# Performance work log

Measured on AMD Instinct MI355X. Metric: run time of the kernel, lower is better.

Reference implementation:

```python
import math
import jax, jax.numpy as jnp
from jax import lax
import numpy as np

D_MODEL = 1024
BATCH = 2
SEQ = 8192
DEPTH = 4
DEC_BATCH = 128
DEC_SEQ = 4
PAST_LEN = 8192

H_A = 4
DK_A = 32
DV_A = 64
RET_CHUNK = 128
RET_THETA = 10000.0
H_B = 8
KV_B = 2
G_B = H_B // KV_B
HD_B = 64
WINDOW = 128
ROPE_THETA = 500000.0
ROT_B = HD_B // 4
W_C = 256
POOL_WINDOWS = (2, 4, 8, 16)
N_POOL = 4
GC = W_C // N_POOL
POOL_HIST = 15
H_D = 4
DK_D = 64
DV_D = 64
HGRN_CHUNK = 16

W_A = H_A * DV_A
W_B = H_B * HD_B
W_D = H_D * DV_D
N_BRANCH = 4
BRANCH_WIDTHS = (W_A, W_B, W_C, W_D)
W_MIX = W_A + W_B + W_C + W_D
IN_WIDTHS = (
    H_A * DK_A, H_A * DK_A, W_A, W_A,
    H_B * HD_B, KV_B * HD_B, KV_B * HD_B, W_B,
    W_C, W_C,
    H_D * DK_D, H_D * DK_D, W_D, W_D,
    N_BRANCH * D_MODEL,
)
D_IN = sum(IN_WIDTHS)
EPS = 1e-6


def rms_norm(x, g=None):
    xf = x.astype(jnp.float32)
    y = xf * lax.rsqrt(jnp.mean(xf * xf, axis=-1, keepdims=True) + EPS)
    if g is not None:
        y = y * g.astype(jnp.float32)
    return y.astype(x.dtype)


def rope(x, pos, rot_dim, theta):
    half = rot_dim // 2
    inv = jnp.power(theta, -jnp.arange(half, dtype=jnp.float32) / half)
    ang = pos.astype(jnp.float32)[:, None] * inv[None, :]
    cos = jnp.cos(ang)[None, :, None, :]
    sin = jnp.sin(ang)[None, :, None, :]
    xf = x.astype(jnp.float32)
    x1 = xf[..., :half]
    x2 = xf[..., half:rot_dim]
    out = jnp.concatenate([x1 * cos - x2 * sin, x2 * cos + x1 * sin, xf[..., rot_dim:]], axis=-1)
    return out.astype(x.dtype)


def retention(q, k, v, s0):
    B, T, H, DK = q.shape
    DV = v.shape[-1]
    C = math.gcd(T, RET_CHUNK)
    n = T // C
    f32 = jnp.float32
    q = q.astype(f32).reshape(B, n, C, H, DK)
    k = k.astype(f32).reshape(B, n, C, H, DK)
    v = v.astype(f32).reshape(B, n, C, H, DV)
    lg = jnp.log1p(-jnp.power(2.0, -5.0 - jnp.arange(H, dtype=f32)))
    idx = jnp.arange(C, dtype=f32)
    rel = idx[:, None] - idx[None, :]
    dmask = jnp.where(rel[None] >= 0, jnp.exp(jnp.maximum(rel, 0.0)[None] * lg[:, None, None]), 0.0)
    scores = jnp.einsum('bnthd,bnshd->bnhts', q, k) * dmask[None, None]
    o = jnp.einsum('bnhts,bnshe->bnthe', scores, v)
    q_dec = q * jnp.exp((idx[:, None] + 1.0) * lg[None, :])[:, :, None]
    k_dec = k * jnp.exp((C - 1.0 - idx)[:, None] * lg[None, :])[:, :, None]
    kv = jnp.einsum('bnshd,bnshe->nbhde', k_dec, v)
    cdec = jnp.exp(C * lg)[None, :, None, None]

    def step(s, kv_n):
        return cdec * s + kv_n, s

    s_fin, s_starts = lax.scan(step, s0.astype(f32), kv)
    o = o + jnp.einsum('bnthd,nbhde->bnthe', q_dec, s_starts)
    return o.reshape(B, T, H, DV), s_fin


def hgrn2_scan(q, k, v, log_f, s0):
    B, T, H, DK = q.shape
    DV = v.shape[-1]
    C = math.gcd(T, HGRN_CHUNK)
    n = T // C
    f32 = jnp.float32
    q = q.astype(f32).reshape(B, n, C, H, DK)
    k = k.astype(f32).reshape(B, n, C, H, DK)
    v = v.astype(f32).reshape(B, n, C, H, DV)
    b = jnp.cumsum(log_f.astype(f32).reshape(B, n, C, H, DK), axis=2)
    causal = jnp.tril(jnp.ones((C, C), dtype=bool))
    diff = b[:, :, :, None] - b[:, :, None, :]
    w = jnp.exp(jnp.where(causal[None, None, :, :, None, None], diff, -jnp.inf))
    scores = jnp.einsum('bnthd,bntshd,bnshd->bnhts', q, w, k)
    o = jnp.einsum('bnhts,bnshe->bnthe', scores, v)
    b_last = b[:, :, -1]
    q_dec = q * jnp.exp(b)
    k_dec = k * jnp.exp(b_last[:, :, None] - b)
    kv = jnp.einsum('bnshd,bnshe->nbhde', k_dec, v)
    cdec = jnp.moveaxis(jnp.exp(b_last), 1, 0)[..., None]

    def step(s, xs):
        dec, kv_n = xs
        return dec * s + kv_n, s

    s_fin, s_starts = lax.scan(step, s0.astype(f32), (cdec, kv))
    o = o + jnp.einsum('bnthd,nbhde->bnthe', q_dec, s_starts)
    return o.reshape(B, T, H, DV), s_fin


def swa_sink_attention(q, k, v, k_buf, v_buf, sink, start):
    B, T = q.shape[:2]
    Bq = WINDOW if T % WINDOW == 0 else T
    nb = T // Bq
    L = WINDOW + Bq
    k_ext = jnp.concatenate([k_buf.astype(k.dtype), k], axis=1)
    v_ext = jnp.concatenate([v_buf.astype(v.dtype), v], axis=1)
    ctx = jnp.arange(nb)[:, None] * Bq + jnp.arange(L)[None, :]
    kb = k_ext[:, ctx].astype(jnp.float32)
    vb = v_ext[:, ctx].astype(jnp.float32)
    qb = q.astype(jnp.float32).reshape(B, nb, Bq, KV_B, G_B, HD_B)
    q_pos = start + jnp.arange(T).reshape(nb, Bq)
    k_pos = start - WINDOW + ctx
    dist = q_pos[:, :, None] - k_pos[:, None, :]
    mask = (dist >= 0) & (dist <= WINDOW) & (k_pos[:, None, :] >= 0)
    s = jnp.einsum('bnqkgd,bnlkd->bnkgql', qb, kb) * (HD_B ** -0.5)
    s = jnp.where(mask[None, :, None, None], s, -jnp.inf)
    sink_col = jnp.broadcast_to(sink.astype(jnp.float32).reshape(KV_B, G_B)[None, None, :, :, None, None],
                                s.shape[:-1] + (1,))
    p = jax.nn.softmax(jnp.concatenate([s, sink_col], axis=-1), axis=-1)[..., :-1]
    o = jnp.einsum('bnkgql,bnlkd->bnqkgd', p, vb)
    return o.reshape(B, T, H_B * HD_B), k_ext[:, -WINDOW:], v_ext[:, -WINDOW:]


def pool_mix(u, hist, w_pool, pool_scale, start):
    B, T, _ = u.shape
    ext_raw = jnp.concatenate([hist.astype(u.dtype), u], axis=1)
    ext = ext_raw.astype(jnp.float32)
    cs = jnp.concatenate([jnp.zeros((B, 1, W_C), jnp.float32), jnp.cumsum(ext, axis=1)], axis=1)
    end = cs[:, POOL_HIST + 1:]
    pos = start + jnp.arange(T)
    outs = []
    for g, w in enumerate(POOL_WINDOWS):
        sl = slice(g * GC, (g + 1) * GC)
        win = end[..., sl] - cs[:, POOL_HIST + 1 - w: POOL_HIST + 1 - w + T, sl]
        cnt = jnp.minimum(pos + 1, w).astype(jnp.float32)[None, :, None]
        outs.append(win / cnt)
    pooled = jnp.concatenate(outs, axis=-1) - u.astype(jnp.float32)
    mixed = jnp.einsum('btgc,gcd->btgd', pooled.reshape(B, T, N_POOL, GC),
                       w_pool.astype(jnp.float32)).reshape(B, T, W_C)
    return mixed * pool_scale.astype(jnp.float32), ext_raw[:, -POOL_HIST:]


def mixer_layer(x, start, s_ret, k_buf, v_buf, p_hist, s_hgrn, lb,
                w_in, w_branch, w_out, g_pre, g_post, sink, w_pool, pool_scale, g_hgrn):
    B, T, _ = x.shape
    dt = x.dtype
    h = rms_norm(x, g_pre)
    proj = h @ w_in
    split_idx = [int(i) for i in np.cumsum(IN_WIDTHS)[:-1]]
    (q_a, k_a, v_a, z_a, q_b, k_b, v_b, z_b, u_c, z_c,
     q_d, f_d, i_d, z_d, gl) = jnp.split(proj, split_idx, axis=-1)
    pos = start + jnp.arange(T)

    qa = rope(q_a.reshape(B, T, H_A, DK_A), pos, DK_A, RET_THETA)
    ka = rope(k_a.reshape(B, T, H_A, DK_A), pos, DK_A, RET_THETA) * (DK_A ** -0.5)
    o_a, s_ret_new = retention(qa, ka, v_a.reshape(B, T, H_A, DV_A), s_ret)
    y_a = (rms_norm(o_a).reshape(B, T, W_A) * jax.nn.silu(z_a.astype(jnp.float32))).astype(dt)

    qb = rope(q_b.reshape(B, T, H_B, HD_B), pos, ROT_B, ROPE_THETA)
    kb = rope(k_b.reshape(B, T, KV_B, HD_B), pos, ROT_B, ROPE_THETA)
    o_b, k_new, v_new = swa_sink_attention(qb, kb, v_b.reshape(B, T, KV_B, HD_B), k_buf, v_buf, sink, start)
    y_b = (o_b * jax.nn.silu(z_b.astype(jnp.float32))).astype(dt)

    o_c, p_new = pool_mix(u_c, p_hist, w_pool, pool_scale, start)
    y_c = (o_c * jax.nn.silu(z_c.astype(jnp.float32))).astype(dt)

    f = lb + (1.0 - lb) * jax.nn.sigmoid(f_d.astype(jnp.float32))
    o_d, s_hgrn_new = hgrn2_scan(jax.nn.silu(q_d.astype(jnp.float32)).reshape(B, T, H_D, DK_D),
                                 (1.0 - f).reshape(B, T, H_D, DK_D),
                                 i_d.reshape(B, T, H_D, DV_D),
                                 jnp.log(f).reshape(B, T, H_D, DK_D), s_hgrn)
    y_d = (rms_norm(o_d, g_hgrn.reshape(H_D, DV_D)).reshape(B, T, W_D)
           * jax.nn.silu(z_d.astype(jnp.float32))).astype(dt)

    gates = jax.nn.sigmoid(gl.reshape(B, T, N_BRANCH, D_MODEL))
    ys = (y_a, y_b, y_c, y_d)
    off = 0
    merged = None
    for i in range(N_BRANCH):
        wd = BRANCH_WIDTHS[i]
        term = gates[:, :, i] * (ys[i] @ w_branch[off:off + wd])
        merged = term if merged is None else merged + term
        off += wd
    out = merged @ w_out
    x_new = x + rms_norm(out, g_post)
    return (x_new, s_ret_new.astype(dt), k_new.astype(dt), v_new.astype(dt),
            p_new.astype(dt), s_hgrn_new.astype(dt))


def trunk(x, start, s_ret, k_buf, v_buf, p_hist, s_hgrn, lb,
          w_in, w_branch, w_out, g_pre, g_post, attn_sink, w_pool, pool_scale, g_hgrn):
    acc = ([], [], [], [], [])
    for l in range(DEPTH):
        x, *st = mixer_layer(x, start, s_ret[l], k_buf[l], v_buf[l], p_hist[l], s_hgrn[l], lb[l],
                             w_in[l], w_branch[l], w_out[l], g_pre[l], g_post[l], attn_sink[l],
                             w_pool[l], pool_scale[l], g_hgrn[l])
        for a, s in zip(acc, st):
            a.append(s)
    return (x, jnp.stack(acc[0]), jnp.stack(acc[1]), jnp.stack(acc[2]),
            jnp.stack(acc[3]), jnp.stack(acc[4]))


def setup_inputs(seed: int = 0) -> dict:
    key = jax.random.key(seed)
    ks = jax.random.split(key, 17)

    def nrm(k, shape, s):
        return jax.random.normal(k, shape, jnp.float32) * s

    return {
        "x_prompt": nrm(ks[0], (BATCH, SEQ, D_MODEL), 1.0),
        "x_sample": nrm(ks[1], (DEC_BATCH, DEC_SEQ, D_MODEL), 1.0),
        "state_ret": nrm(ks[2], (DEPTH, DEC_BATCH, H_A, DK_A, DV_A), 0.5),
        "cache_swa_k": nrm(ks[3], (DEPTH, DEC_BATCH, WINDOW, KV_B, HD_B), 1.0),
        "cache_swa_v": nrm(ks[4], (DEPTH, DEC_BATCH, WINDOW, KV_B, HD_B), 1.0),
        "state_pool": nrm(ks[5], (DEPTH, DEC_BATCH, POOL_HIST, W_C), 1.0),
        "state_hgrn": nrm(ks[6], (DEPTH, DEC_BATCH, H_D, DK_D, DV_D), 0.5),
        "w_in": nrm(ks[7], (DEPTH, D_MODEL, D_IN), D_MODEL ** -0.5),
        "w_branch": nrm(ks[8], (DEPTH, W_MIX, D_MODEL), (W_MIX // N_BRANCH) ** -0.5),
        "w_out": nrm(ks[9], (DEPTH, D_MODEL, D_MODEL), D_MODEL ** -0.5),
        "g_pre": 1.0 + nrm(ks[10], (DEPTH, D_MODEL), 0.1),
        "g_post": 1.0 + nrm(ks[11], (DEPTH, D_MODEL), 0.1),
        "attn_sink": nrm(ks[12], (DEPTH, H_B), 0.5),
        "w_pool": nrm(ks[13], (DEPTH, N_POOL, GC, GC), GC ** -0.5),
        "pool_scale": 1.0 + nrm(ks[14], (DEPTH, W_C), 0.1),
        "g_hgrn": 1.0 + nrm(ks[15], (DEPTH, W_D), 0.1),
        "lower_bounds": nrm(ks[16], (DEPTH, H_D * DK_D), 0.1),
    }


def reference(x_prompt, x_sample, state_ret, cache_swa_k, cache_swa_v, state_pool, state_hgrn,
              w_in, w_branch, w_out, g_pre, g_post, attn_sink, w_pool, pool_scale, g_hgrn,
              lower_bounds):
    lb = jnp.cumsum(jax.nn.softmax(lower_bounds.astype(jnp.float32), axis=0), axis=0)
    lb = lb - lb[0]
# ... rest of the reference not shown
```

## Files before the change

### kernel.hip

```cpp
#include <hip/hip_runtime.h>
#include <hip/hip_cooperative_groups.h>
#include <cstdio>
#include <cstdint>
#include <cmath>
namespace cg = cooperative_groups;

#define LAS __attribute__((address_space(3)))
typedef unsigned short bf16_t;
typedef short bf16x8 __attribute__((ext_vector_type(8)));
typedef float f32x4 __attribute__((ext_vector_type(4)));
typedef unsigned u32x4 __attribute__((ext_vector_type(4)));

constexpr int M_TOT = 16896, M_P = 16384, DM = 1024, DIN = 7680, NPROJ = 3584, NGATE = 4096, WMIX = 1280;
constexpr int C_QA = 0, C_KA = 128, C_VA = 256, C_ZA = 512, C_QB = 768, C_KB = 1280, C_VB = 1408, C_ZB = 1536, C_UC = 2048, C_ZC = 2304,
              C_QD = 2560, C_FD = 2816, C_ID = 3072, C_ZD = 3328;
constexpr int Y_A = 0, Y_B = 256, Y_C = 768, Y_D = 1024;
constexpr size_t O_YP = 0, O_YS = 16777216, O_RETP = 17301504, O_KP = 17367040, O_VP = 17498112, O_POOLP = 17629184, O_HGRNP = 17659904,
                 O_RETS = 17790976, O_KS = 21985280, O_VS = 30373888, O_POOLS = 38762496, O_HGRNS = 40728576, O_END = 49117184;
constexpr float EPS = 1e-6f;
constexpr int NPOS = 8196;

constexpr size_t MiB = 1u << 20;
constexpr size_t WS_ROPEA = 1 * MiB;
constexpr size_t WS_ROPEB = 3 * MiB;
// ... 22 lines not shown
    int ph_lo, ph_hi, coop, pad;
};

__device__ __forceinline__ float bf2f(bf16_t v) { return __uint_as_float(((unsigned)v) << 16); }
__device__ __forceinline__ bf16_t f2bf(float f) { unsigned u = __float_as_uint(f); return (bf16_t)((u + 0x7fffu + ((u >> 16) & 1u)) >> 16); }
__device__ __forceinline__ unsigned pk2(float lo, float hi) { return (unsigned)f2bf(lo) | ((unsigned)f2bf(hi) << 16); }
__device__ __forceinline__ float lo16(unsigned u) { return __uint_as_float(u << 16); }
__device__ __forceinline__ float hi16(unsigned u) { return __uint_as_float(u & 0xffff0000u); }
__device__ __forceinline__ float sigmoid_(float x) { return 1.f / (1.f + __expf(-x)); }
__device__ __forceinline__ float silu_(float x) { return x / (1.f + __expf(-x)); }
__device__ __forceinline__ float wave_sum(float v) {
    v += __shfl_xor(v, 32); v += __shfl_xor(v, 16); v += __shfl_xor(v, 8); v += __shfl_xor(v, 4); v += __shfl_xor(v, 2); v += __shfl_xor(v, 1); return v;
}
__device__ __forceinline__ float quad16_sum(float v) { v += __shfl_xor(v, 8); v += __shfl_xor(v, 4); v += __shfl_xor(v, 2); v += __shfl_xor(v, 1); return v; }
__device__ __forceinline__ float quad16_max(float v) { v = fmaxf(v, __shfl_xor(v, 8)); v = fmaxf(v, __shfl_xor(v, 4)); v = fmaxf(v, __shfl_xor(v, 2)); v = fmaxf(v, __shfl_xor(v, 1)); return v; }
__device__ __forceinline__ f32x4 mfma16(bf16x8 a, bf16x8 b, f32x4 c) { return __builtin_amdgcn_mfma_f32_16x16x32_bf16(a, b, c, 0, 0, 0); }
__device__ __forceinline__ f32x4 mma_tile(const bf16_t* As, int lda, const bf16_t* Bs, int ldb, int K, f32x4 acc, int lane) {
    const bf16_t* ap = As + (lane & 15) * lda + (lane >> 4) * 8;
    const bf16_t* bp = Bs + (lane & 15) * ldb + (lane >> 4) * 8;
    for (int k = 0; k < K; k += 32) acc = mfma16(*(const bf16x8*)(ap + k), *(const bf16x8*)(bp + k), acc);
    return acc;
}

namespace pg8 {
constexpr int BM = 256, BK = 64, HALF = 128, HTB = HALF * BK * 2, STAGE_BYTES = 8 * HTB, NXCD = 8, WGM = 8;
__host__ __device__ __forceinline__ int lds_byte(int r, int c) { const int st = (r >> 4) * 2 + (c >> 5), rr = r & 15, cc = c & 31, ob = rr * 64 + cc * 2; return st * 1024 + (ob ^ (((ob >> 9) & 1) << 5)); }
__host__ __device__ __forceinline__ void stage_rc(int b, int& R, int& C) { const int st = b / 1024, sb = b % 1024, swz = sb ^ (((sb >> 9) & 1) << 5); R = (st >> 1) * 16 + swz / 64; C = (st & 1) * 32 + (swz % 64) / 2; }
__host__ __device__ __forceinline__ int perm32(int rho) { const int n = rho >> 4, i = rho & 15; return 8 * (i >> 2) + 4 * n + (i & 3); }

struct Unit { int pm, pn, k0, nt, br; };
struct Gemm { const bf16_t* A; const bf16_t* Bt; int lda, ldb; };

struct StaticOrder {
    int nM, nN, nwg, G, c, nt;
    __device__ void init(int M, int N, int K, int G_, int c_) { nM = M / BM; nN = N / BM; nwg = nM * nN; G = G_; c = c_; nt = K / BK; }
    __device__ bool next(int i, Unit& u) const {
        const long L = (long)i * G + c; if (L >= nwg) return false;
        int wgid = (int)L; { const int q = nwg / NXCD, r = nwg % NXCD, xcd = wgid % NXCD, off = wgid / NXCD; wgid = (xcd < r ? xcd * (q + 1) : r * (q + 1) + (xcd - r) * q) + off; }
        const int nig = WGM * nN, gid = wgid / nig, fm = gid * WGM, gsz = (nM - fm) < WGM ? (nM - fm) : WGM;
        u.pm = fm + ((wgid % nig) % gsz); u.pn = (wgid % nig) / gsz; u.k0 = 0; u.nt = nt; u.br = 0; return true;
    }
};
struct TileOrder {
    int ntiles, G, c, nt;
    __device__ bool next(int i, Unit& u) const { const int t = i * G + c; if (t >= ntiles) return false; u.pm = t >> 2; u.pn = t & 3; u.k0 = 0; u.nt = nt; u.br = 0; return true; }
};
// ... 58 lines not shown
        } else {
#pragma unroll
            for (int ai = 0; ai < 2; ++ai)
#pragma unroll
                for (int mp = 0; mp < 2; ++mp) {
                    u32x4 g[2][2];
#pragma unroll
                    for (int mm = 0; mm < 2; ++mm)
#pragma unroll
                        for (int bj = 0; bj < 2; ++bj) g[mm][bj] = *(const u32x4*)(gbase + (size_t)(ai * HALF + (mp * 2 + mm) * 16) * NGATE + bj * HALF);
#pragma unroll
                    for (int mm = 0; mm < 2; ++mm)
#pragma unroll
                        for (int bj = 0; bj < 2; ++bj) { const int m = mp * 2 + mm;
                            f32x4 v0 = acc[ai][bj][m][0], v1 = acc[ai][bj][m][1]; scale8(v0, v1, g[mm][bj]);
                            u32x4 w; w.x = pk2(v0[0], v0[1]); w.y = pk2(v0[2], v0[3]); w.z = pk2(v1[0], v1[1]); w.w = pk2(v1[2], v1[3]);
                            *(u32x4*)(mb + (size_t)(row0 + ai * HALF + m * 16) * DM + col0 + bj * HALF) = w; }
                }
        }
    }
};
struct EpiF32 {
    static __device__ __forceinline__ bool reset(const Unit&) { return true; }
    float* o;
    __device__ __forceinline__ void operator()(f32x4 (&acc)[2][2][4][2], const Unit& u, int wr, int wc, int fr, int fq) const {
        const int row0 = u.pm * BM + wr * 64 + fr, col0 = u.pn * BM + wc * 32 + 8 * fq;
#pragma unroll
        for (int ai = 0; ai < 2; ++ai)
#pragma unroll
            for (int m = 0; m < 4; ++m) { float* rowp = o + (size_t)(row0 + ai * HALF + m * 16) * DM + col0;
#pragma unroll
                for (int bj = 0; bj < 2; ++bj) { *(f32x4*)(rowp + bj * HALF) = acc[ai][bj][m][0]; *(f32x4*)(rowp + bj * HALF + 4) = acc[ai][bj][m][1]; } }
    }
};

template <class Epi, class Sched>
__device__ __forceinline__ void gemm_phase(LAS unsigned char* lds, const Gemm g, const Sched& S, const Epi& E, const int tid) {
    const int wid = __builtin_amdgcn_readfirstlane(tid >> 6), lane = tid & 63, wr = wid >> 2, wc = wid & 3, fr = lane & 15, fq = lane >> 4;
    unsigned voffA[2], voffB[2];
#pragma unroll
    for (int i = 0; i < 2; ++i) { int R, C; stage_rc(tid * 16 + i * 8192, R, C); const int Rb = (R & ~31) + perm32(R & 31);
        voffA[i] = (unsigned)(R * g.lda + C) * 2u; voffB[i] = (unsigned)(Rb * g.ldb + C) * 2u; }
    const size_t kstep = (size_t)(BK * 2);
    const size_t hstepA = (size_t)HALF * g.lda * 2, hstepB = (size_t)HALF * g.ldb * 2;
    const size_t tstepA = 2 * hstepA, tstepB = 2 * hstepB;
    const unsigned ldsw = (unsigned)wid * 1024u;
    const int aoff = lds_byte(wr * 64 + fr, fq * 8), boff = lds_byte(wc * 32 + fr, fq * 8);
#define PG8_SA(b, h) (((b) * 2 + (h)) * HTB)
#define PG8_SB(b, h) ((4 + (b) * 2 + (h)) * HTB)
#define PG8_STAGE(bufoff, gbase, voff) do { _Pragma("unroll") for (int _i = 0; _i < 2; ++_i) \
        __builtin_amdgcn_global_load_lds((const unsigned*)((const char*)(gbase) + (voff)[_i]), (LAS unsigned*)(lds + (bufoff) + ldsw + _i * 8192), 16, 0, 0); } while (0)
#define PG8_LDA(dst, b, h) do { _Pragma("unroll") for (int m = 0; m < 4; ++m) _Pragma("unroll") for (int k = 0; k < 2; ++k) dst[m][k] = *(const LAS bf16x8*)(lds + PG8_SA(b, h) + aoff + m * 2048 + k * 1024); } while (0)
#define PG8_LDB(dst, b, h) do { _Pragma("unroll") for (int n = 0; n < 2; ++n) _Pragma("unroll") for (int k = 0; k < 2; ++k) dst[n][k] = *(const LAS bf16x8*)(lds + PG8_SB(b, h) + boff + n * 2048 + k * 1024); } while (0)
#define PG8_MMA(ai, bj, At, Bt) do { __builtin_amdgcn_s_setprio(1); _Pragma("unroll") for (int m = 0; m < 4; ++m) _Pragma("unroll") for (int n = 0; n < 2; ++n) _Pragma("unroll") for (int k = 0; k < 2; ++k) \
        acc[ai][bj][m][n] = __builtin_amdgcn_mfma_f32_16x16x32_bf16(Bt[n][k], At[m][k], acc[ai][bj][m][n], 0, 0, 0); __builtin_amdgcn_s_setprio(0); } while (0)
// ... 177 lines not shown
    for (int i = gt; i < NPOS * 24; i += gn) {
        int pos, f; double inv;
        if (i < NPOS * 16) { pos = i >> 4; f = i & 15; inv = P.invA[f]; } else { const int k = i - NPOS * 16; pos = k >> 3; f = k & 7; inv = P.invB[f]; }
        double r = (double)pos * inv * INV_2PI; r -= floor(r);
        const float a = (float)(r * TWO_PI);
        const float cs = cosf(a), sn = sinf(a);
        if (i < NPOS * 16) { C.ropeAc[i] = cs; C.ropeAs[i] = sn; } else { C.ropeBc[i - NPOS * 16] = cs; C.ropeBs[i - NPOS * 16] = sn; }
    }
    for (int c = gt; c < 256; c += gn) {
        const float v0 = P.lower_bounds[c], v1 = P.lower_bounds[256 + c], v2 = P.lower_bounds[512 + c], v3 = P.lower_bounds[768 + c];
        const float m = fmaxf(fmaxf(v0, v1), fmaxf(v2, v3));
        const float e0 = expf(v0 - m), e1 = expf(v1 - m), e2 = expf(v2 - m), e3 = expf(v3 - m), inv = 1.f / (e0 + e1 + e2 + e3);
        C.lbt[c] = 0.f; C.lbt[256 + c] = e1 * inv; C.lbt[512 + c] = (e1 + e2) * inv; C.lbt[768 + c] = (e1 + e2 + e3) * inv;
    }
}

__device__ __forceinline__ void attn_prompt_unit(const Params& P, Ctx& C, int l, int b, int qb, int kvh, unsigned char* lds) {
    const int tid = C.tid, lane = C.lane, w = C.w, fr = lane & 15, fq = lane >> 4;
    bf16_t* Ks = (bf16_t*)lds;
    bf16_t* Vt = (bf16_t*)(lds + 36864);
    bf16_t* Ps = (bf16_t*)(lds + 36864 + 35840) + w * (16 * 168);
    const int t0 = qb * 128; const size_t R0 = (size_t)b * 8192 + t0;
    const bool last = (qb == 63);
    for (int i = tid; i < 256 * 7; i += NTHREADS) {
        const int kk = i / 7, task = i - kk * 7, tk = t0 - 128 + kk;
        bf16_t* dst = Ks + kk * 72;
        if (tk < 0) { const u32x4 z = {0u, 0u, 0u, 0u}; if (task == 0) { *(u32x4*)dst = z; *(u32x4*)(dst + 8) = z; } else *(u32x4*)(dst + (task + 1) * 8) = z; }
        else {
            const bf16_t* src = C.proj + (size_t)(b * 8192 + tk) * NPROJ + C_KB + kvh * 64;
            float* kp = P.out + O_KP + ((((size_t)l * 2 + b) * 128 + (kk - 128)) * 2 + kvh) * 64;
            if (task == 0) {
                const u32x4 a = *(const u32x4*)src, bb = *(const u32x4*)(src + 8);
                const float4 c0 = *(const float4*)(C.ropeBc + tk * 8), c1 = *(const float4*)(C.ropeBc + tk * 8 + 4), s0 = *(const float4*)(C.ropeBs + tk * 8), s1 = *(const float4*)(C.ropeBs + tk * 8 + 4);
                const float x1[8] = {lo16(a.x), hi16(a.x), lo16(a.y), hi16(a.y), lo16(a.z), hi16(a.z), lo16(a.w), hi16(a.w)};
                const float x2[8] = {lo16(bb.x), hi16(bb.x), lo16(bb.y), hi16(bb.y), lo16(bb.z), hi16(bb.z), lo16(bb.w), hi16(bb.w)};
                const float cs[8] = {c0.x, c0.y, c0.z, c0.w, c1.x, c1.y, c1.z, c1.w}, sn[8] = {s0.x, s0.y, s0.z, s0.w, s1.x, s1.y, s1.z, s1.w};
                float r1[8], r2[8];
#pragma unroll
                for (int j = 0; j < 8; ++j) { r1[j] = x1[j] * cs[j] - x2[j] * sn[j]; r2[j] = x2[j] * cs[j] + x1[j] * sn[j]; }
                u32x4 o1, o2; o1.x = pk2(r1[0], r1[1]); o1.y = pk2(r1[2], r1[3]); o1.z = pk2(r1[4], r1[5]); o1.w = pk2(r1[6], r1[7]);
                o2.x = pk2(r2[0], r2[1]); o2.y = pk2(r2[2], r2[3]); o2.z = pk2(r2[4], r2[5]); o2.w = pk2(r2[6], r2[7]);
                *(u32x4*)dst = o1; *(u32x4*)(dst + 8) = o2;
                if (last && kk >= 128) {
#pragma unroll
                    for (int j = 0; j < 8; ++j) { kp[j] = r1[j]; kp[8 + j] = r2[j]; } }
            } else {
                const int c = task + 1; const u32x4 a = *(const u32x4*)(src + c * 8); *(u32x4*)(dst + c * 8) = a;
                if (last && kk >= 128) { float* o = kp + c * 8; o[0] = lo16(a.x); o[1] = hi16(a.x); o[2] = lo16(a.y); o[3] = hi16(a.y); o[4] = lo16(a.z); o[5] = hi16(a.z); o[6] = lo16(a.w); o[7] = hi16(a.w); }
            }
        }
    }
    for (int i = tid; i < 256 * 8; i += NTHREADS) {
        const int kk = i & 255, c = i >> 8, tk = t0 - 128 + kk;
        u32x4 a = {0u, 0u, 0u, 0u};
        if (tk >= 0) a = *(const u32x4*)(C.proj + (size_t)(b * 8192 + tk) * NPROJ + C_VB + kvh * 64 + c * 8);
        bf16_t* d = Vt + (c * 8) * 280 + kk;
        d[0] = (bf16_t)(a.x & 0xffff); d[280] = (bf16_t)(a.x >> 16); d[560] = (bf16_t)(a.y & 0xffff); d[840] = (bf16_t)(a.y >> 16);
        d[1120] = (bf16_t)(a.z & 0xffff); d[1400] = (bf16_t)(a.z >> 16); d[1680] = (bf16_t)(a.w & 0xffff); d[1960] = (bf16_t)(a.w >> 16);
        if (last && kk >= 128) { float* o = P.out + O_VP + ((((size_t)l * 2 + b) * 128 + (kk - 128)) * 2 + kvh) * 64 + c * 8;
            o[0] = lo16(a.x); o[1] = hi16(a.x); o[2] = lo16(a.y); o[3] = hi16(a.y); o[4] = lo16(a.z); o[5] = hi16(a.z); o[6] = lo16(a.w); o[7] = hi16(a.w); }
    }
    for (int i = tid; i < 64 * 24; i += NTHREADS) Vt[(i / 24) * 280 + 256 + (i % 24)] = 0;
    for (int i = lane; i < 16 * 16; i += 64) Ps[(i >> 4) * 168 + 144 + (i & 15)] = 0;
    __syncthreads();
    const int tq = t0 + w * 16 + fr;
    for (int g = 0; g < 4; ++g) {
        const int h = kvh * 4 + g;
        const bf16_t* qsrc = C.proj + (R0 + w * 16 + fr) * NPROJ + C_QB + h * 64;
        u32x4 q0 = *(const u32x4*)(qsrc + fq * 8); const u32x4 q1 = *(const u32x4*)(qsrc + 32 + fq * 8);
        if (fq < 2) {
            const u32x4 qp = *(const u32x4*)(qsrc + (fq ^ 1) * 8);
            const float4 c0 = *(const float4*)(C.ropeBc + tq * 8), c1 = *(const float4*)(C.ropeBc + tq * 8 + 4), s0 = *(const float4*)(C.ropeBs + tq * 8), s1 = *(const float4*)(C.ropeBs + tq * 8 + 4);
            const float sg = fq == 0 ? -1.f : 1.f;
            const float own[8] = {lo16(q0.x), hi16(q0.x), lo16(q0.y), hi16(q0.y), lo16(q0.z), hi16(q0.z), lo16(q0.w), hi16(q0.w)};
            const float par[8] = {lo16(qp.x), hi16(qp.x), lo16(qp.y), hi16(qp.y), lo16(qp.z), hi16(qp.z), lo16(qp.w), hi16(qp.w)};
            const float cs[8] = {c0.x, c0.y, c0.z, c0.w, c1.x, c1.y, c1.z, c1.w}, sn[8] = {s0.x, s0.y, s0.z, s0.w, s1.x, s1.y, s1.z, s1.w};
            float r[8];
#pragma unroll
            for (int j = 0; j < 8; ++j) r[j] = own[j] * cs[j] + sg * par[j] * sn[j];
            q0.x = pk2(r[0], r[1]); q0.y = pk2(r[2], r[3]); q0.z = pk2(r[4], r[5]); q0.w = pk2(r[6], r[7]);
        }
        const bf16x8 qa0 = __builtin_bit_cast(bf16x8, q0), qa1 = __builtin_bit_cast(bf16x8, q1);
        f32x4 S[9];
#pragma unroll
        for (int jt = 0; jt < 9; ++jt) {
            const bf16_t* kp = Ks + ((w + jt) * 16 + fr) * 72 + fq * 8;
            f32x4 a = {0.f, 0.f, 0.f, 0.f};
            a = mfma16(qa0, *(const bf16x8*)kp, a); a = mfma16(qa1, *(const bf16x8*)(kp + 32), a);
// ... 55 lines not shown
    { const int c = tid & 255, rh = tid >> 8, g = c >> 6, wn = 2 << g;
      for (int r = rh * 32; r < rh * 32 + 32; ++r) {
          float s = 0.f; for (int j = 0; j < wn; ++j) s += bf2f(U[(r + 15 - j) * 256 + c]);
          const int pos = t0 + r; const float cnt = (float)(pos + 1 < wn ? pos + 1 : wn);
          const float u = bf2f(U[(r + 15) * 256 + c]);
          A[r * 264 + c] = f2bf(s / cnt - u);
          if (t0 == 8128 && r >= 49) P.out[O_POOLP + (((size_t)l * 2 + b) * 15 + (r - 49)) * 256 + c] = u;
      } }
    __syncthreads();
    for (int tl = w; tl < 64; tl += 8) { const int rt = tl >> 4, ct = tl & 15, g = ct >> 2;
        f32x4 acc = {0.f, 0.f, 0.f, 0.f};
        acc = mma_tile(A + rt * 16 * 264 + g * 64, 264, Wt + (g * 64 + (ct & 3) * 16) * 72, 72, 64, acc, lane);
        const int c = ct * 16 + fr; const float sc = P.pool_scale[l * 256 + c];
        float zz[4];
#pragma unroll
        for (int j = 0; j < 4; ++j) zz[j] = bf2f(C.proj[(R0 + rt * 16 + fq * 4 + j) * NPROJ + C_ZC + c]);
#pragma unroll
        for (int j = 0; j < 4; ++j) { const size_t row = R0 + rt * 16 + fq * 4 + j;
            C.y[row * WMIX + Y_C + c] = f2bf(acc[j] * sc * silu_(zz[j])); }
    }
    __syncthreads();
}

__device__ __forceinline__ void unpack8(const u32x4 a, float (&x)[8]) { x[0] = lo16(a.x); x[1] = hi16(a.x); x[2] = lo16(a.y); x[3] = hi16(a.y); x[4] = lo16(a.z); x[5] = hi16(a.z); x[6] = lo16(a.w); x[7] = hi16(a.w); }
__device__ __forceinline__ u32x4 pack8(const float (&x)[8]) { u32x4 w; w.x = pk2(x[0], x[1]); w.y = pk2(x[2], x[3]); w.z = pk2(x[4], x[5]); w.w = pk2(x[6], x[7]); return w; }
template <bool IS_D, bool KV>
__device__ __forceinline__ void lin_chunk(const Params& P, Ctx& C, int l, int b, int n, unsigned char* lds) {
    const int lane = C.lane, w = C.w, fr = lane & 15, fq = lane >> 4;
    constexpr int DK = IS_D ? 64 : 32, NCG = DK / 8, HPR = KV ? 4 : 2;
    constexpr int SLOT = KV ? 18432 : 53248, VP = KV ? 72 : 136;
    const size_t R0 = (size_t)b * 8192 + n * 64;
    const bf16_t* prow = C.proj + (R0 + lane) * NPROJ;
    for (int h0 = 0; h0 < 4; h0 += HPR) {
        for (int task = w; task < HPR * NCG; task += 8) {
            const int hh = task / NCG, cg = task % NCG, h = h0 + hh, d0 = cg * 8;
            unsigned char* slot = lds + hh * SLOT;
            float q[8], k[8], Bt[8], Bm[8], Bl[8];
            if (IS_D) {
                float qv[8], fv[8]; unpack8(*(const u32x4*)(prow + C_QD + h * 64 + d0), qv); unpack8(*(const u32x4*)(prow + C_FD + h * 64 + d0), fv);
                const float4 l0 = *(const float4*)(C.lbt + l * 256 + h * 64 + d0), l1 = *(const float4*)(C.lbt + l * 256 + h * 64 + d0 + 4);
                const float lb[8] = {l0.x, l0.y, l0.z, l0.w, l1.x, l1.y, l1.z, l1.w};
#pragma unroll
                for (int j = 0; j < 8; ++j) { const float f = lb[j] + (1.f - lb[j]) * sigmoid_(fv[j]); q[j] = silu_(qv[j]); k[j] = 1.f - f;
                    float v = __logf(f);
#pragma unroll
                    for (int off = 1; off < 64; off <<= 1) { const float u = __shfl_up(v, off); if (lane >= off) v += u; }
                    Bt[j] = v; Bm[j] = __shfl(v, 31); Bl[j] = __shfl(v, 63); }
                if (KV && lane == 63) {
#pragma unroll
                    for (int j = 0; j < 8; ++j) C.decd[(size_t)(b * 128 + n) * 256 + h * 64 + d0 + j] = __expf(Bl[j]); }
            } else {
                const float lg = log1pf(-exp2f(-5.f - (float)h));
                const int i0 = d0 & 15, pos = n * 64 + lane;
                float q1[8], q2[8], k1[8], k2[8];
                unpack8(*(const u32x4*)(prow + C_QA + h * 32 + i0), q1); unpack8(*(const u32x4*)(prow + C_QA + h * 32 + 16 + i0), q2);
                unpack8(*(const u32x4*)(prow + C_KA + h * 32 + i0), k1); unpack8(*(const u32x4*)(prow + C_KA + h * 32 + 16 + i0), k2);
                const float4 c0 = *(const float4*)(C.ropeAc + pos * 16 + i0), c1 = *(const float4*)(C.ropeAc + pos * 16 + i0 + 4), s0 = *(const float4*)(C.ropeAs + pos * 16 + i0), s1 = *(const float4*)(C.ropeAs + pos * 16 + i0 + 4);
                const float cs[8] = {c0.x, c0.y, c0.z, c0.w, c1.x, c1.y, c1.z, c1.w}, sn[8] = {s0.x, s0.y, s0.z, s0.w, s1.x, s1.y, s1.z, s1.w};
#pragma unroll
                for (int j = 0; j < 8; ++j) {
                    q[j] = d0 < 16 ? q1[j] * cs[j] - q2[j] * sn[j] : q2[j] * cs[j] + q1[j] * sn[j];
                    k[j] = (d0 < 16 ? k1[j] * cs[j] - k2[j] * sn[j] : k2[j] * cs[j] + k1[j] * sn[j]) * 0.17677669529663687f;
                    Bt[j] = (float)(lane + 1) * lg; Bm[j] = 32.f * lg; Bl[j] = 64.f * lg; }
            }
            if (!KV) {
                bf16_t* Qh = (bf16_t*)slot; bf16_t* Kh = (bf16_t*)(slot + 9216); bf16_t* PQ = (bf16_t*)(slot + 18432);
                float a[8], c[8], e[8];
#pragma unroll
                for (int j = 0; j < 8; ++j) { a[j] = q[j] * __expf(Bt[j] - Bm[j]); c[j] = k[j] * __expf(Bm[j] - Bt[j]); e[j] = q[j] * __expf(Bt[j]); }
                *(u32x4*)(Qh + lane * 72 + d0) = pack8(a); *(u32x4*)(Kh + lane * 72 + d0) = pack8(c); *(u32x4*)(PQ + lane * 136 + 64 + d0) = pack8(e);
            } else {
                bf16_t* KdT = (bf16_t*)slot;
#pragma unroll
                for (int j = 0; j < 8; ++j) KdT[(d0 + j) * 72 + lane] = f2bf(k[j] * __expf(Bl[j] - Bt[j]));
            }
        }
        for (int task = w; task < HPR * 8; task += 8) {
            const int hh = task >> 3, e0 = (task & 7) * 8, h = h0 + hh;
            bf16_t* VS = (bf16_t*)(lds + hh * SLOT + (KV ? 9216 : 35840));
            const u32x4 v = *(const u32x4*)(prow + (IS_D ? C_ID : C_VA) + h * 64 + e0);
            bf16_t* d = VS + e0 * VP + lane;
            d[0] = (bf16_t)(v.x & 0xffff); d[VP] = (bf16_t)(v.x >> 16); d[2 * VP] = (bf16_t)(v.y & 0xffff); d[3 * VP] = (bf16_t)(v.y >> 16);
            d[4 * VP] = (bf16_t)(v.z & 0xffff); d[5 * VP] = (bf16_t)(v.z >> 16); d[6 * VP] = (bf16_t)(v.w & 0xffff); d[7 * VP] = (bf16_t)(v.w >> 16);
            if (!KV && lane < DK) {
                const float* sp = (IS_D ? C.kvd : C.kva) + ((size_t)(b * 128 + n) * 4 + h) * (DK * 64) + lane * 64 + e0;
                const float4 s0 = *(const float4*)sp, s1 = *(const float4*)(sp + 4);
                bf16_t* ds = VS + e0 * VP + 64 + lane;
                ds[0] = f2bf(s0.x); ds[VP] = f2bf(s0.y); ds[2 * VP] = f2bf(s0.z); ds[3 * VP] = f2bf(s0.w); ds[4 * VP] = f2bf(s1.x); ds[5 * VP] = f2bf(s1.y); ds[6 * VP] = f2bf(s1.z); ds[7 * VP] = f2bf(s1.w);
            }
        }
        __syncthreads();
        if (KV) {
            constexpr int TPH = (DK / 16) * 4;
            for (int tl = w; tl < 4 * TPH; tl += 8) { const int hh = tl / TPH, r = tl % TPH, dt = r >> 2, et = r & 3, h = h0 + hh;
                const bf16_t* KdT = (const bf16_t*)(lds + hh * SLOT); const bf16_t* VT = (const bf16_t*)(lds + hh * SLOT + 9216);
                f32x4 acc = {0.f, 0.f, 0.f, 0.f};
                acc = mma_tile(KdT + dt * 16 * 72, 72, VT + et * 16 * 72, 72, 64, acc, lane);
                float* kvbase = (IS_D ? C.kvd : C.kva) + ((size_t)(b * 128 + n) * 4 + h) * (DK * 64);
#pragma unroll
                for (int j = 0; j < 4; ++j) kvbase[(dt * 16 + fq * 4 + j) * 64 + et * 16 + fr] = acc[j]; }
// ... 188 lines not shown
    for (int br = 0; br < 4; ++br)
#pragma unroll
        for (int j = 0; j < 4; ++j) gv[br][j] = bf2f(C.gates[(size_t)(r0 + fq * 4 + j) * NGATE + br * 1024 + c0 + fr]);
#pragma unroll
    for (int br = 0; br < 4; ++br) {
        const int k0 = br == 0 ? 0 : (br == 1 ? 256 : (br == 2 ? 768 : 1024)), k1 = br == 0 ? 256 : (br == 1 ? 768 : (br == 2 ? 1024 : 1280));
#pragma unroll 8
        for (int k = k0; k < k1; k += 32) acc = mfma16(*(const bf16x8*)(A + k), *(const bf16x8*)(B + k), acc);
#pragma unroll
        for (int j = 0; j < 4; ++j) { float sc = gv[br][j]; if (br < 3) sc *= __builtin_amdgcn_rcpf(gv[br + 1][j]); acc[j] *= sc; }
    }
#pragma unroll
    for (int j = 0; j < 4; ++j) C.mb[(size_t)(r0 + fq * 4 + j) * DM + c0 + fr] = f2bf(acc[j]);
}
__device__ __forceinline__ void sample_out_tile(Ctx& C, int l, int tile) {
    const int lane = C.lane, w = C.w, fr = lane & 15, fq = lane >> 4;
    const int r0 = M_P + (tile >> 4) * 32 + (w >> 2) * 16, c0 = (tile & 15) * 64 + (w & 3) * 16;
    const bf16_t* A = C.mb + (size_t)(r0 + fr) * DM + fq * 8;
    const bf16_t* B = C.wout + (size_t)l * DM * DM + (size_t)(c0 + fr) * DM + fq * 8;
    f32x4 acc = {0.f, 0.f, 0.f, 0.f};
#pragma unroll 8
    for (int k = 0; k < DM; k += 32) acc = mfma16(*(const bf16x8*)(A + k), *(const bf16x8*)(B + k), acc);
#pragma unroll
    for (int j = 0; j < 4; ++j) C.of[(size_t)(r0 + fq * 4 + j) * DM + c0 + fr] = acc[j];
}

__device__ __forceinline__ void phase_scan(const Params& P, Ctx& C, int l) {
    for (int g = C.bx * NTHREADS + C.tid; g < 49152; g += C.G * NTHREADS) {
        const bool isA = g < 16384;
        const int gg = isA ? g : g - 16384;
        const int b = isA ? (gg >> 13) : (gg >> 14), r = isA ? (gg & 8191) : (gg & 16383), h = isA ? (r >> 11) : (r >> 12), de = isA ? (r & 2047) : (r & 4095);
        float* base = isA ? C.kva + ((size_t)(b * 128) * 4 + h) * 2048 + de : C.kvd + ((size_t)(b * 128) * 4 + h) * 4096 + de;
        const size_t stride = isA ? 8192 : 16384;
        const float* dp = C.decd + (size_t)(b * 128) * 256 + h * 64 + (de >> 6);
        const float decA = __expf(64.f * log1pf(-exp2f(-5.f - (float)h)));
        const float* lp = base; float* sp = base; const float* dlp = dp;
        float S = 0.f, va[16], da[16];
#pragma unroll
        for (int i = 0; i < 16; ++i) { va[i] = *lp; lp += stride; da[i] = isA ? decA : *dlp; dlp += 256; }
        for (int blk = 0; blk < 8; ++blk) {
            float vb[16], db[16];
            if (blk < 7) {
#pragma unroll
                for (int i = 0; i < 16; ++i) { vb[i] = *lp; lp += stride; db[i] = isA ? decA : *dlp; dlp += 256; } }
#pragma unroll
            for (int i = 0; i < 16; ++i) { *sp = S; sp += stride; S = da[i] * S + va[i]; }
#pragma unroll
            for (int i = 0; i < 16; ++i) { va[i] = vb[i]; da[i] = db[i]; }
        }
        float* fin = isA ? P.out + O_RETP + (((size_t)l * 2 + b) * 4 + h) * 2048 + de : P.out + O_HGRNP + (((size_t)l * 2 + b) * 4 + h) * 4096 + de;
        *fin = S;
    }
}

__device__ __forceinline__ void phase_finalize(const Params& P, Ctx& C, int l) {
    const int lane = C.lane; const int stride = C.G * 8;
    for (int row0 = C.bx * 8 + C.w; row0 < M_TOT; row0 += 2 * stride) {
        const int row1 = row0 + stride; const bool has1 = row1 < M_TOT; const int r1 = has1 ? row1 : row0;
        const float4* oA = (const float4*)(C.of + (size_t)row0 * DM); float4* xA = (float4*)(P.out + (size_t)row0 * DM);
        const float4* oB = (const float4*)(C.of + (size_t)r1 * DM); float4* xB = (float4*)(P.out + (size_t)r1 * DM);
        float4 o0[4], x0[4], o1[4], x1[4]; float ss0 = 0.f, ss1 = 0.f;
#pragma unroll
        for (int i = 0; i < 4; ++i) { o0[i] = oA[lane + 64 * i]; x0[i] = xA[lane + 64 * i]; o1[i] = oB[lane + 64 * i]; x1[i] = xB[lane + 64 * i]; }
#pragma unroll
        for (int i = 0; i < 4; ++i) { ss0 += o0[i].x * o0[i].x + o0[i].y * o0[i].y + o0[i].z * o0[i].z + o0[i].w * o0[i].w; ss1 += o1[i].x * o1[i].x + o1[i].y * o1[i].y + o1[i].z * o1[i].z + o1[i].w * o1[i].w; }
        ss0 = wave_sum(ss0); ss1 = wave_sum(ss1);
        const float ra = rsqrtf(ss0 * (1.f / DM) + EPS), rb = rsqrtf(ss1 * (1.f / DM) + EPS);
        float s0 = 0.f, s1 = 0.f;
#pragma unroll
        for (int i = 0; i < 4; ++i) { const float4 g = ((const float4*)(P.g_post + l * DM))[lane + 64 * i];
            x0[i].x += o0[i].x * ra * g.x; x0[i].y += o0[i].y * ra * g.y; x0[i].z += o0[i].z * ra * g.z; x0[i].w += o0[i].w * ra * g.w;
            x1[i].x += o1[i].x * rb * g.x; x1[i].y += o1[i].y * rb * g.y; x1[i].z += o1[i].z * rb * g.z; x1[i].w += o1[i].w * rb * g.w;
            xA[lane + 64 * i] = x0[i]; if (has1) xB[lane + 64 * i] = x1[i];
            s0 += x0[i].x * x0[i].x + x0[i].y * x0[i].y + x0[i].z * x0[i].z + x0[i].w * x0[i].w; s1 += x1[i].x * x1[i].x + x1[i].y * x1[i].y + x1[i].z * x1[i].z + x1[i].w * x1[i].w; }
        if (l < 3) { s0 = wave_sum(s0); s1 = wave_sum(s1); const float qa = rsqrtf(s0 * (1.f / DM) + EPS), qb = rsqrtf(s1 * (1.f / DM) + EPS);
#pragma unroll
            for (int i = 0; i < 4; ++i) { const float4 g = ((const float4*)(P.g_pre + (l + 1) * DM))[lane + 64 * i];
                uint2 ov; ov.x = pk2(x0[i].x * qa * g.x, x0[i].y * qa * g.y); ov.y = pk2(x0[i].z * qa * g.z, x0[i].w * qa * g.w);
                ((uint2*)(C.h + (size_t)row0 * DM))[lane + 64 * i] = ov;
                if (has1) { uint2 ow; ow.x = pk2(x1[i].x * qb * g.x, x1[i].y * qb * g.y); ow.y = pk2(x1[i].z * qb * g.z, x1[i].w * qb * g.w);
                    ((uint2*)(C.h + (size_t)row1 * DM))[lane + 64 * i] = ow; } } }
    }
}

#ifndef PH_MASK
#define PH_MASK 2047
// ... 37 lines not shown
                    if (u < 256) { if (PH_MASK & 4) attn_prompt_unit(P, C, l, u >> 7, (u & 127) >> 1, u & 1, lds); }
                    else if (u < 512) { if (PH_MASK & 32) lin_chunk<false, true>(P, C, l, (u - 256) >> 7, (u - 256) & 127, lds); }
                    else if (u < 768) { if (PH_MASK & 32) lin_chunk<true, true>(P, C, l, (u - 512) >> 7, (u - 512) & 127, lds); }
                    else if (u < 1024) { const int v = u - 768; if (PH_MASK & 8) { if (v < 128) { if (!(PH_MASK & 4096)) sample_b_unit(P, C, l, v, lds); } else { if (!(PH_MASK & 8192)) sample_adc_unit(P, C, l, v - 128, lds); } } }
                    else { if (PH_MASK & 16) pool_prompt_unit(P, C, l, u - 1024, lds); }
                }
            } else if (sp == 2) { if (PH_MASK & 64) phase_scan(P, C, l); }
            else if (sp == 3) {
                for (int u = bx; u < 512; u += C.G) {
                    asm volatile("" : "+v"(C.tid)); C.lane = C.tid & 63; C.w = __builtin_amdgcn_readfirstlane(C.tid >> 6);
                    if (u < 256) { if (PH_MASK & 128) lin_chunk<false, false>(P, C, l, u >> 7, u & 127, lds); }
                    else { if (PH_MASK & 128) lin_chunk<true, false>(P, C, l, (u - 256) >> 7, (u - 256) & 127, lds); }
                }
            } else if (sp == 4) {
              if (PH_MASK & 256) {
                for (int t = bx; t < 256; t += C.G) sample_branch_tile(C, l, t);
                pg8::Gemm g{C.y, C.wb + (size_t)l * DM * WMIX, WMIX, WMIX}; pg8::BranchOrder S{256, C.G, vcu};
                pg8::EpiBranch E{C.gates, C.mb};
                pg8::gemm_phase<pg8::EpiBranch, pg8::BranchOrder>(ldsl, g, S, E, C.tid); }
            } else if (sp == 5) {
              if (PH_MASK & 512) {
                for (int t = bx; t < 256; t += C.G) sample_out_tile(C, l, t);
                pg8::Gemm g{C.mb, C.wout + (size_t)l * DM * DM, DM, DM}; pg8::TileOrder S{256, C.G, vcu, DM / 64};
                pg8::EpiF32 E{C.of};
                pg8::gemm_phase<pg8::EpiF32, pg8::TileOrder>(ldsl, g, S, E, C.tid); }
            } else { if (PH_MASK & 1024) phase_finalize(P, C, l); }
        }
        }
        if (ph + 1 < P.ph_hi && P.coop) { if (ph == 0) cg::this_grid().sync(); else xcd_barrier((unsigned*)P.ws, bst); }
    }
}

#ifndef N_LAUNCH_MODE
#define N_LAUNCH_MODE 1
#endif
extern "C" void kernel_launch(void* const* d_in, const int* in_sizes, int n_in, void* d_out, int out_size, void* d_ws, size_t ws_size, hipStream_t stream) {
    static int grid = 0;
    if (grid == 0) {
        if (n_in != 17 || (size_t)out_size != O_END || ws_size < WS_END) { fprintf(stderr, "kernel_launch: unexpected sizes n_in %d out %d ws %zu\n", n_in, out_size, ws_size); grid = -1; return; }
        int dev = 0, cus = 0, per_cu = 0;
        hipGetDevice(&dev); hipDeviceGetAttribute(&cus, hipDeviceAttributeMultiprocessorCount, dev);
        if (hipFuncSetAttribute((const void*)fwd_kernel, hipFuncAttributeMaxDynamicSharedMemorySize, LDS_BYTES) != hipSuccess) { fprintf(stderr, "hipFuncSetAttribute failed\n"); grid = -1; return; }
        if (hipOccupancyMaxActiveBlocksPerMultiprocessor(&per_cu, (const void*)fwd_kernel, NTHREADS, LDS_BYTES) != hipSuccess || per_cu < 1) { fprintf(stderr, "occupancy query: %d\n", per_cu); per_cu = 1; }
        (void)hipGetLastError();
        grid = cus * 1;
        if (per_cu < 1) grid = -1;
    }
// ... 24 lines not shown
```

Measured before the change: 2.991 ms.

## Store output-projection result as bf16 and restructure SWA/linear-chunk loaders

The output-projection GEMM epilogue and the sample tile now write bf16 instead of fp32 into the intermediate buffer, and the finalize phase reads and unpacks bf16, halving that buffer's traffic. The SWA chunk loader drops the per-element fp32 cache writes from its load loops; on the last chunk it copies the K/V window from LDS after the barrier instead. The loader loops and the lin_chunk task loops are turned into fixed-count unrolled loops, and decay values are buffered so the decd writes happen outside the scan loop. Rounding the pre-norm output to bf16 adds precision loss before the RMSNorm and residual add.

After: 2.924 ms. 1.02x faster.

```diff
diff --git a/kernel.hip b/kernel.hip
--- a/kernel.hip
+++ b/kernel.hip
@@ -68,6 +68,9 @@
     return acc;
 }
 
+__device__ __forceinline__ void unpack8(const u32x4 a, float (&x)[8]) { x[0] = lo16(a.x); x[1] = hi16(a.x); x[2] = lo16(a.y); x[3] = hi16(a.y); x[4] = lo16(a.z); x[5] = hi16(a.z); x[6] = lo16(a.w); x[7] = hi16(a.w); }
+__device__ __forceinline__ u32x4 pack8(const float (&x)[8]) { u32x4 w; w.x = pk2(x[0], x[1]); w.y = pk2(x[2], x[3]); w.z = pk2(x[4], x[5]); w.w = pk2(x[6], x[7]); return w; }
+
 namespace pg8 {
 constexpr int BM = 256, BK = 64, HALF = 128, HTB = HALF * BK * 2, STAGE_BYTES = 8 * HTB, NXCD = 8, WGM = 8;
 __host__ __device__ __forceinline__ int lds_byte(int r, int c) { const int st = (r >> 4) * 2 + (c >> 5), rr = r & 15, cc = c & 31, ob = rr * 64 + cc * 2; return st * 1024 + (ob ^ (((ob >> 9) & 1) << 5)); }
@@ -172,15 +175,17 @@
 };
 struct EpiF32 {
     static __device__ __forceinline__ bool reset(const Unit&) { return true; }
-    float* o;
+    bf16_t* o;
     __device__ __forceinline__ void operator()(f32x4 (&acc)[2][2][4][2], const Unit& u, int wr, int wc, int fr, int fq) const {
         const int row0 = u.pm * BM + wr * 64 + fr, col0 = u.pn * BM + wc * 32 + 8 * fq;
 #pragma unroll
         for (int ai = 0; ai < 2; ++ai)
 #pragma unroll
-            for (int m = 0; m < 4; ++m) { float* rowp = o + (size_t)(row0 + ai * HALF + m * 16) * DM + col0;
-#pragma unroll
-                for (int bj = 0; bj < 2; ++bj) { *(f32x4*)(rowp + bj * HALF) = acc[ai][bj][m][0]; *(f32x4*)(rowp + bj * HALF + 4) = acc[ai][bj][m][1]; } }
+            for (int m = 0; m < 4; ++m) { bf16_t* rowp = o + (size_t)(row0 + ai * HALF + m * 16) * DM + col0;
+#pragma unroll
+                for (int bj = 0; bj < 2; ++bj) { const f32x4 v0 = acc[ai][bj][m][0], v1 = acc[ai][bj][m][1];
+                    u32x4 w; w.x = pk2(v0[0], v0[1]); w.y = pk2(v0[2], v0[3]); w.z = pk2(v1[0], v1[1]); w.w = pk2(v1[2], v1[3]);
+                    *(u32x4*)(rowp + bj * HALF) = w; } }
     }
 };
 
@@ -404,48 +409,45 @@
     bf16_t* Ps = (bf16_t*)(lds + 36864 + 35840) + w * (16 * 168);
     const int t0 = qb * 128; const size_t R0 = (size_t)b * 8192 + t0;
     const bool last = (qb == 63);
-    for (int i = tid; i < 256 * 7; i += NTHREADS) {
+#pragma unroll 2
+    for (int it = 0; it < 4; ++it) { const int i = tid + it * NTHREADS;
+      if (i < 256 * 7) {
         const int kk = i / 7, task = i - kk * 7, tk = t0 - 128 + kk;
         bf16_t* dst = Ks + kk * 72;
         if (tk < 0) { const u32x4 z = {0u, 0u, 0u, 0u}; if (task == 0) { *(u32x4*)dst = z; *(u32x4*)(dst + 8) = z; } else *(u32x4*)(dst + (task + 1) * 8) = z; }
         else {
             const bf16_t* src = C.proj + (size_t)(b * 8192 + tk) * NPROJ + C_KB + kvh * 64;
-            float* kp = P.out + O_KP + ((((size_t)l * 2 + b) * 128 + (kk - 128)) * 2 + kvh) * 64;
             if (task == 0) {
                 const u32x4 a = *(const u32x4*)src, bb = *(const u32x4*)(src + 8);
                 const float4 c0 = *(const float4*)(C.ropeBc + tk * 8), c1 = *(const float4*)(C.ropeBc + tk * 8 + 4), s0 = *(const float4*)(C.ropeBs + tk * 8), s1 = *(const float4*)(C.ropeBs + tk * 8 + 4);
-                const float x1[8] = {lo16(a.x), hi16(a.x), lo16(a.y), hi16(a.y), lo16(a.z), hi16(a.z), lo16(a.w), hi16(a.w)};
-                const float x2[8] = {lo16(bb.x), hi16(bb.x), lo16(bb.y), hi16(bb.y), lo16(bb.z), hi16(bb.z), lo16(bb.w), hi16(bb.w)};
+                float x1[8], x2[8]; unpack8(a, x1); unpack8(bb, x2);
                 const float cs[8] = {c0.x, c0.y, c0.z, c0.w, c1.x, c1.y, c1.z, c1.w}, sn[8] = {s0.x, s0.y, s0.z, s0.w, s1.x, s1.y, s1.z, s1.w};
                 float r1[8], r2[8];
 #pragma unroll
                 for (int j = 0; j < 8; ++j) { r1[j] = x1[j] * cs[j] - x2[j] * sn[j]; r2[j] = x2[j] * cs[j] + x1[j] * sn[j]; }
-                u32x4 o1, o2; o1.x = pk2(r1[0], r1[1]); o1.y = pk2(r1[2], r1[3]); o1.z = pk2(r1[4], r1[5]); o1.w = pk2(r1[6], r1[7]);
-                o2.x = pk2(r2[0], r2[1]); o2.y = pk2(r2[2], r2[3]); o2.z = pk2(r2[4], r2[5]); o2.w = pk2(r2[6], r2[7]);
-                *(u32x4*)dst = o1; *(u32x4*)(dst + 8) = o2;
-                if (last && kk >= 128) {
-#pragma unroll
-                    for (int j = 0; j < 8; ++j) { kp[j] = r1[j]; kp[8 + j] = r2[j]; } }
-            } else {
-                const int c = task + 1; const u32x4 a = *(const u32x4*)(src + c * 8); *(u32x4*)(dst + c * 8) = a;
-                if (last && kk >= 128) { float* o = kp + c * 8; o[0] = lo16(a.x); o[1] = hi16(a.x); o[2] = lo16(a.y); o[3] = hi16(a.y); o[4] = lo16(a.z); o[5] = hi16(a.z); o[6] = lo16(a.w); o[7] = hi16(a.w); }
-            }
-        }
-    }
-    for (int i = tid; i < 256 * 8; i += NTHREADS) {
+                *(u32x4*)dst = pack8(r1); *(u32x4*)(dst + 8) = pack8(r2);
+            } else { const int c = task + 1; *(u32x4*)(dst + c * 8) = *(const u32x4*)(src + c * 8); }
+        }
+      } }
+#pragma unroll
+    for (int it = 0; it < 4; ++it) { const int i = tid + it * NTHREADS;
         const int kk = i & 255, c = i >> 8, tk = t0 - 128 + kk;
         u32x4 a = {0u, 0u, 0u, 0u};
         if (tk >= 0) a = *(const u32x4*)(C.proj + (size_t)(b * 8192 + tk) * NPROJ + C_VB + kvh * 64 + c * 8);
         bf16_t* d = Vt + (c * 8) * 280 + kk;
         d[0] = (bf16_t)(a.x & 0xffff); d[280] = (bf16_t)(a.x >> 16); d[560] = (bf16_t)(a.y & 0xffff); d[840] = (bf16_t)(a.y >> 16);
         d[1120] = (bf16_t)(a.z & 0xffff); d[1400] = (bf16_t)(a.z >> 16); d[1680] = (bf16_t)(a.w & 0xffff); d[1960] = (bf16_t)(a.w >> 16);
-        if (last && kk >= 128) { float* o = P.out + O_VP + ((((size_t)l * 2 + b) * 128 + (kk - 128)) * 2 + kvh) * 64 + c * 8;
-            o[0] = lo16(a.x); o[1] = hi16(a.x); o[2] = lo16(a.y); o[3] = hi16(a.y); o[4] = lo16(a.z); o[5] = hi16(a.z); o[6] = lo16(a.w); o[7] = hi16(a.w); }
     }
     for (int i = tid; i < 64 * 24; i += NTHREADS) Vt[(i / 24) * 280 + 256 + (i % 24)] = 0;
     for (int i = lane; i < 16 * 16; i += 64) Ps[(i >> 4) * 168 + 144 + (i & 15)] = 0;
     __syncthreads();
+    if (last) {
+        for (int i = tid; i < 128 * 64; i += NTHREADS) { const int wq = i >> 6, d = i & 63;
+            const size_t o = ((((size_t)l * 2 + b) * 128 + wq) * 2 + kvh) * 64 + d;
+            P.out[O_KP + o] = bf2f(Ks[(128 + wq) * 72 + d]); P.out[O_VP + o] = bf2f(Vt[d * 280 + 128 + wq]); }
+    }
     const int tq = t0 + w * 16 + fr;
+#pragma unroll
     for (int g = 0; g < 4; ++g) {
         const int h = kvh * 4 + g;
         const bf16_t* qsrc = C.proj + (R0 + w * 16 + fr) * NPROJ + C_QB + h * 64;
@@ -547,8 +549,6 @@
     __syncthreads();
 }
 
-__device__ __forceinline__ void unpack8(const u32x4 a, float (&x)[8]) { x[0] = lo16(a.x); x[1] = hi16(a.x); x[2] = lo16(a.y); x[3] = hi16(a.y); x[4] = lo16(a.z); x[5] = hi16(a.z); x[6] = lo16(a.w); x[7] = hi16(a.w); }
-__device__ __forceinline__ u32x4 pack8(const float (&x)[8]) { u32x4 w; w.x = pk2(x[0], x[1]); w.y = pk2(x[2], x[3]); w.z = pk2(x[4], x[5]); w.w = pk2(x[6], x[7]); return w; }
 template <bool IS_D, bool KV>
 __device__ __forceinline__ void lin_chunk(const Params& P, Ctx& C, int l, int b, int n, unsigned char* lds) {
     const int lane = C.lane, w = C.w, fr = lane & 15, fq = lane >> 4;
@@ -557,7 +557,9 @@
     const size_t R0 = (size_t)b * 8192 + n * 64;
     const bf16_t* prow = C.proj + (R0 + lane) * NPROJ;
     for (int h0 = 0; h0 < 4; h0 += HPR) {
-        for (int task = w; task < HPR * NCG; task += 8) {
+        float decv[(HPR * NCG) / 8][8];
+#pragma unroll
+        for (int ti = 0; ti < (HPR * NCG) / 8; ++ti) { const int task = w + ti * 8;
             const int hh = task / NCG, cg = task % NCG, h = h0 + hh, d0 = cg * 8;
             unsigned char* slot = lds + hh * SLOT;
             float q[8], k[8], Bt[8], Bm[8], Bl[8];
@@ -571,9 +573,8 @@
 #pragma unroll
                     for (int off = 1; off < 64; off <<= 1) { const float u = __shfl_up(v, off); if (lane >= off) v += u; }
                     Bt[j] = v; Bm[j] = __shfl(v, 31); Bl[j] = __shfl(v, 63); }
-                if (KV && lane == 63) {
-#pragma unroll
-                    for (int j = 0; j < 8; ++j) C.decd[(size_t)(b * 128 + n) * 256 + h * 64 + d0 + j] = __expf(Bl[j]); }
+#pragma unroll
+                for (int j = 0; j < 8; ++j) decv[ti][j] = Bl[j];
             } else {
                 const float lg = log1pf(-exp2f(-5.f - (float)h));
                 const int i0 = d0 & 15, pos = n * 64 + lane;
@@ -600,7 +601,13 @@
                 for (int j = 0; j < 8; ++j) KdT[(d0 + j) * 72 + lane] = f2bf(k[j] * __expf(Bl[j] - Bt[j]));
             }
         }
-        for (int task = w; task < HPR * 8; task += 8) {
+        if (IS_D && KV && lane == 63) {
+#pragma unroll
+            for (int ti = 0; ti < (HPR * NCG) / 8; ++ti) { const int task = w + ti * 8, h = h0 + task / NCG, d0 = (task % NCG) * 8;
+#pragma unroll
+                for (int j = 0; j < 8; ++j) C.decd[(size_t)(b * 128 + n) * 256 + h * 64 + d0 + j] = __expf(decv[ti][j]); } }
+#pragma unroll
+        for (int tv = 0; tv < HPR; ++tv) { const int task = w + tv * 8;
             const int hh = task >> 3, e0 = (task & 7) * 8, h = h0 + hh;
             bf16_t* VS = (bf16_t*)(lds + hh * SLOT + (KV ? 9216 : 35840));
             const u32x4 v = *(const u32x4*)(prow + (IS_D ? C_ID : C_VA) + h * 64 + e0);
@@ -835,7 +842,7 @@
 #pragma unroll 8
     for (int k = 0; k < DM; k += 32) acc = mfma16(*(const bf16x8*)(A + k), *(const bf16x8*)(B + k), acc);
 #pragma unroll
-    for (int j = 0; j < 4; ++j) C.of[(size_t)(r0 + fq * 4 + j) * DM + c0 + fr] = acc[j];
+    for (int j = 0; j < 4; ++j) ((bf16_t*)C.of)[(size_t)(r0 + fq * 4 + j) * DM + c0 + fr] = f2bf(acc[j]);
 }
 
 __device__ __forceinline__ void phase_scan(const Params& P, Ctx& C, int l) {
@@ -870,11 +877,12 @@
     const int lane = C.lane; const int stride = C.G * 8;
     for (int row0 = C.bx * 8 + C.w; row0 < M_TOT; row0 += 2 * stride) {
         const int row1 = row0 + stride; const bool has1 = row1 < M_TOT; const int r1 = has1 ? row1 : row0;
-        const float4* oA = (const float4*)(C.of + (size_t)row0 * DM); float4* xA = (float4*)(P.out + (size_t)row0 * DM);
-        const float4* oB = (const float4*)(C.of + (size_t)r1 * DM); float4* xB = (float4*)(P.out + (size_t)r1 * DM);
+        const uint2* oA = (const uint2*)((const bf16_t*)C.of + (size_t)row0 * DM); float4* xA = (float4*)(P.out + (size_t)row0 * DM);
+        const uint2* oB = (const uint2*)((const bf16_t*)C.of + (size_t)r1 * DM); float4* xB = (float4*)(P.out + (size_t)r1 * DM);
         float4 o0[4], x0[4], o1[4], x1[4]; float ss0 = 0.f, ss1 = 0.f;
 #pragma unroll
-        for (int i = 0; i < 4; ++i) { o0[i] = oA[lane + 64 * i]; x0[i] = xA[lane + 64 * i]; o1[i] = oB[lane + 64 * i]; x1[i] = xB[lane + 64 * i]; }
+        for (int i = 0; i < 4; ++i) { const uint2 pa = oA[lane + 64 * i], pb = oB[lane + 64 * i]; x0[i] = xA[lane + 64 * i]; x1[i] = xB[lane + 64 * i];
+            o0[i] = make_float4(lo16(pa.x), hi16(pa.x), lo16(pa.y), hi16(pa.y)); o1[i] = make_float4(lo16(pb.x), hi16(pb.x), lo16(pb.y), hi16(pb.y)); }
 #pragma unroll
         for (int i = 0; i < 4; ++i) { ss0 += o0[i].x * o0[i].x + o0[i].y * o0[i].y + o0[i].z * o0[i].z + o0[i].w * o0[i].w; ss1 += o1[i].x * o1[i].x + o1[i].y * o1[i].y + o1[i].z * o1[i].z + o1[i].w * o1[i].w; }
         ss0 = wave_sum(ss0); ss1 = wave_sum(ss1);
@@ -958,7 +966,7 @@
               if (PH_MASK & 512) {
                 for (int t = bx; t < 256; t += C.G) sample_out_tile(C, l, t);
                 pg8::Gemm g{C.mb, C.wout + (size_t)l * DM * DM, DM, DM}; pg8::TileOrder S{256, C.G, vcu, DM / 64};
-                pg8::EpiF32 E{C.of};
+                pg8::EpiF32 E{(bf16_t*)C.of};
                 pg8::gemm_phase<pg8::EpiF32, pg8::TileOrder>(ldsl, g, S, E, C.tid); }
             } else { if (PH_MASK & 1024) phase_finalize(P, C, l); }
         }
```
